# Kernel optimization log

Measured on AMD Instinct MI355X. Metric: run time of the kernel, lower is better.

The kernel has to match this reference:

```python
"""Hybrid bidirectional encoder trunk (2 layers) applied to two request groups with shared weights.

Each layer (Hymba-style parallel head groups, Conformer macaron, adaLN conditioning):
  x += 1/2 * g1 * FFN1(mod1(RMSNorm(x)))
  x += g2 * W_out[ norm_A(convmixer) || norm_B(spatial-gating mixer) ] (both from ONE W_in of mod2(RMSNorm(x)))
  x += 1/2 * g3 * FFN2(mod3(RMSNorm(x)))
then one final RMSNorm.
Inputs : x_prompt (BATCH, SEQ, D_MODEL), x_sample (DEC_BATCH, DEC_SEQ, D_MODEL),
         c_prompt (BATCH, D_MODEL), c_sample (DEC_BATCH, D_MODEL), weights.
Outputs: (y_prompt (BATCH, SEQ, D_MODEL), y_sample (DEC_BATCH, DEC_SEQ, D_MODEL)).
"""
import jax, jax.numpy as jnp
from jax import lax

D_MODEL = 1024
BATCH = 8
SEQ = 4096
DEPTH = 2
DEC_BATCH = 2
DEC_SEQ = 16384

HEAD_DIM = 64
N_HEADS_CONV = 8
N_HEADS_SG = 8
D_CONV = N_HEADS_CONV * HEAD_DIM
D_SG = N_HEADS_SG * HEAD_DIM
D_MIX = D_CONV + D_SG
D_IN = 3 * D_CONV + 2 * D_SG
CONV_WIDTH = 3
CHUNK = 128
D_FF = 2816
N_MOD = 9
EPS = 1e-6


def rms_norm(x, g):
    xf = x.astype(jnp.float32)
    y = xf * lax.rsqrt(jnp.mean(xf * xf, axis=-1, keepdims=True) + EPS)
    return (y * g.astype(jnp.float32)).astype(x.dtype)


def layer_norm(x, g):
    xf = x.astype(jnp.float32)
    mu = jnp.mean(xf, axis=-1, keepdims=True)
    d = xf - mu
    y = d * lax.rsqrt(jnp.mean(d * d, axis=-1, keepdims=True) + EPS)
    return (y * g.astype(jnp.float32)).astype(x.dtype)


def swiglu(h, w1, w2):
    gate, up = jnp.split(h @ w1, 2, axis=-1)
    return (jax.nn.silu(gate) * up) @ w2


def centred_depthwise_conv3(h, w):
    hp = jnp.pad(h, ((0, 0), (1, 1), (0, 0)))
    return hp[:, :-2] * w[0] + hp[:, 1:-1] * w[1] + hp[:, 2:] * w[2]


def token_mixing(h, w_in, conv_w, sg_norm_g, sg_ws, sg_bs, grp_norm_g, w_out):
    bsz, seq, _ = h.shape
    z = h @ w_in
    b_gate = z[..., :D_CONV]
    c_gate = z[..., D_CONV:2 * D_CONV]
    x_in = z[..., 2 * D_CONV:3 * D_CONV]
    uv = jax.nn.gelu(z[..., 3 * D_CONV:], approximate=False)
    y_a = b_gate * centred_depthwise_conv3(c_gate * x_in, conv_w)
    u, v = uv[..., :D_SG], uv[..., D_SG:]
    v = layer_norm(v, sg_norm_g)
    vc = v.reshape(bsz, seq // CHUNK, CHUNK, N_HEADS_SG, HEAD_DIM)
    sv = jnp.einsum('hpq,bnqhd->bnphd', sg_ws, vc) + sg_bs.T[None, None, :, :, None]
    y_b = u * sv.reshape(bsz, seq, D_SG)
    y = jnp.concatenate([rms_norm(y_a, grp_norm_g[:D_CONV]),
                         rms_norm(y_b, grp_norm_g[D_CONV:])], axis=-1)
    return y @ w_out


def trunk(x, c, ada_w, ada_b, norm_g, ffn_w1, ffn_w2, mix_w_in, conv_w,
          sg_norm_g, sg_ws, sg_bs, grp_norm_g, mix_w_out, final_g):
    bsz = x.shape[0]
    sc = jax.nn.silu(c)
    for l in range(DEPTH):
        mod = (sc @ ada_w[l] + ada_b[l]).reshape(bsz, N_MOD, 1, D_MODEL)

        def modulate(t, k):
            return rms_norm(t, norm_g[l, k]) * (1 + mod[:, 3 * k + 1]) + mod[:, 3 * k]

        x = x + 0.5 * mod[:, 2] * swiglu(modulate(x, 0), ffn_w1[l, 0], ffn_w2[l, 0])
        x = x + mod[:, 5] * token_mixing(modulate(x, 1), mix_w_in[l], conv_w[l], sg_norm_g[l],
                                         sg_ws[l], sg_bs[l], grp_norm_g[l], mix_w_out[l])
        x = x + 0.5 * mod[:, 8] * swiglu(modulate(x, 2), ffn_w1[l, 1], ffn_w2[l, 1])
    return rms_norm(x, final_g)


def setup_inputs(seed: int = 0) -> dict:
    key = jax.random.key(seed)
    ks = jax.random.split(key, 20)
    f32 = jnp.float32
    nrm = lambda k, s, sc: jax.random.normal(k, s, f32) * sc
    return {
        "x_prompt": nrm(ks[0], (BATCH, SEQ, D_MODEL), 1.0),
        "x_sample": nrm(ks[1], (DEC_BATCH, DEC_SEQ, D_MODEL), 1.0),
        "c_prompt": nrm(ks[2], (BATCH, D_MODEL), 1.0),
        "c_sample": nrm(ks[3], (DEC_BATCH, D_MODEL), 1.0),
        "ada_w": nrm(ks[4], (DEPTH, D_MODEL, N_MOD * D_MODEL), 0.5 * D_MODEL ** -0.5),
        "ada_b": nrm(ks[5], (DEPTH, N_MOD * D_MODEL), 0.01),
        "norm_g": 1.0 + nrm(ks[6], (DEPTH, 3, D_MODEL), 0.02),
        "ffn_w1": nrm(ks[7], (DEPTH, 2, D_MODEL, 2 * D_FF), D_MODEL ** -0.5),
        "ffn_w2": nrm(ks[8], (DEPTH, 2, D_FF, D_MODEL), D_FF ** -0.5),
        "mix_w_in": nrm(ks[9], (DEPTH, D_MODEL, D_IN), D_MODEL ** -0.5),
        "conv_w": nrm(ks[10], (DEPTH, CONV_WIDTH, D_CONV), CONV_WIDTH ** -0.5),
        "sg_norm_g": 1.0 + nrm(ks[11], (DEPTH, D_SG), 0.02),
        "sg_ws": nrm(ks[12], (DEPTH, N_HEADS_SG, CHUNK, CHUNK), CHUNK ** -0.5),
        "sg_bs": 1.0 + nrm(ks[13], (DEPTH, N_HEADS_SG, CHUNK), 0.01),
        "grp_norm_g": 1.0 + nrm(ks[14], (DEPTH, D_MIX), 0.02),
        "mix_w_out": nrm(ks[15], (DEPTH, D_MIX, D_MODEL), D_MIX ** -0.5),
        "final_g": 1.0 + nrm(ks[16], (D_MODEL,), 0.02),
    }


def reference(x_prompt, x_sample, c_prompt, c_sample, ada_w, ada_b, norm_g, ffn_w1, ffn_w2,
              mix_w_in, conv_w, sg_norm_g, sg_ws, sg_bs, grp_norm_g, mix_w_out, final_g):
    y_prompt = trunk(x_prompt, c_prompt, ada_w, ada_b, norm_g, ffn_w1, ffn_w2, mix_w_in, conv_w,
                     sg_norm_g, sg_ws, sg_bs, grp_norm_g, mix_w_out, final_g)
    y_sample = trunk(x_sample, c_sample, ada_w, ada_b, norm_g, ffn_w1, ffn_w2, mix_w_in, conv_w,
                     sg_norm_g, sg_ws, sg_bs, grp_norm_g, mix_w_out, final_g)
    return (y_prompt, y_sample)
```

## Files before the change

kernel.hip:

```cpp
#include <hip/hip_runtime.h>
#include <hip/hip_cooperative_groups.h>
#include <cstdio>
#include <cstdint>
namespace cg = cooperative_groups;

#ifndef MK_ONE_LAUNCH
#define MK_ONE_LAUNCH 1
#endif

constexpr int D = 1024, FF = 2816, NUP = 2 * FF, DIN = 2560, ZW = 2048;
constexpr int MTOT = 65536, MP = 32768;
constexpr int NBATCH = 10, NMOD = 9 * D;
constexpr float EPS = 1e-6f;
constexpr int NWAVES = 8, NTHREADS = 512;
constexpr int NPHASES = 25;

constexpr size_t MiB = 1u << 20;
constexpr size_t WS_MOD = 1 * MiB;
constexpr size_t WS_GM = 2 * MiB;
constexpr size_t WS_SV = 3 * MiB;
constexpr size_t WS_RSS = 5 * MiB;
constexpr size_t WS_VST = 9 * MiB;
constexpr size_t WS_WSG = 13 * MiB;
constexpr size_t WS_W1T = 14 * MiB;
constexpr size_t WS_W2T = 58 * MiB;
constexpr size_t WS_WINT = 80 * MiB;
constexpr size_t WS_WOUTT = 90 * MiB;
constexpr size_t WS_XG = 94 * MiB;
constexpr size_t WS_ZH = 222 * MiB;
constexpr size_t WS_END = 478 * MiB;
constexpr int SV_LAYER = NBATCH * (NUP + DIN + NUP);

constexpr int LDS_BYTES = 147456;

namespace pg8 {
#define PG8_LAS __attribute__((address_space(3)))
typedef unsigned short bf16_t;
typedef short bf16x8 __attribute__((ext_vector_type(8)));
typedef float f32x4 __attribute__((ext_vector_type(4)));
typedef float f32x2 __attribute__((ext_vector_type(2)));
typedef unsigned u32x4 __attribute__((ext_vector_type(4)));
typedef unsigned u32x2 __attribute__((ext_vector_type(2)));
constexpr int BM = 256, BK = 64, HALF = 128, HTB = HALF * BK * 2, STAGE_BYTES = 8 * HTB, NXCD = 8, WGM = 8;

__host__ __device__ __forceinline__ int lds_byte(int r, int c) { const int st = (r >> 4) * 2 + (c >> 5), rr = r & 15, cc = c & 31, ob = rr * 64 + cc * 2; return st * 1024 + (ob ^ (((ob >> 9) & 1) << 5)); }
__host__ __device__ __forceinline__ void stage_rc(int b, int& R, int& C) { const int st = b / 1024, sb = b % 1024, swz = sb ^ (((sb >> 9) & 1) << 5); R = (st >> 1) * 16 + swz / 64; C = (st & 1) * 32 + (swz % 64) / 2; }
__host__ __device__ __forceinline__ int perm32(int rho) { const int n = rho >> 4, i = rho & 15; return 8 * (i >> 2) + 4 * n + (i & 3); }

struct Unit { int pm, pn; };
struct Gemm { const bf16_t* A; const bf16_t* Bt; int M, N, K, lda; };

struct StaticOrder {
    int nM, nN, nwg, G, c;
    __host__ __device__ void init(int M, int N, int G_, int c_) { nM = M / BM; nN = N / BM; nwg = nM * nN; G = G_; c = c_; }
    __host__ __device__ bool next(int i, Unit& u) const {
        const long L = (long)i * G + c; if (L >= nwg) return false;
        int wgid = (int)L; { const int q = nwg / NXCD, r = nwg % NXCD, xcd = wgid % NXCD, off = wgid / NXCD; wgid = (xcd < r ? xcd * (q + 1) : r * (q + 1) + (xcd - r) * q) + off; }
        const int nig = WGM * nN, gid = wgid / nig, fm = gid * WGM, gsz = (nM - fm) < WGM ? (nM - fm) : WGM;
        u.pm = fm + ((wgid % nig) % gsz); u.pn = (wgid % nig) / gsz; return true;
    }
};

__device__ __forceinline__ unsigned cvt_pk_bf16(float lo, float hi) { unsigned r; asm volatile("v_cvt_pk_bf16_f32 %0, %1, %2" : "=v"(r) : "v"(lo), "v"(hi)); return r; }
__device__ __forceinline__ f32x2 gelu_pk(f32x2 v) {
    const f32x2 av = __builtin_elementwise_abs(v), d = av * 0.2316418882f + 1.0f;
    f32x2 t; t.x = __builtin_amdgcn_rcpf(d.x); t.y = __builtin_amdgcn_rcpf(d.y);
    f32x2 q = t * 0.5307027145f + (-0.7265760135f); q = q * t + 0.7107068705f; q = q * t + (-0.142248368f); q = q * t + 0.127414796f; q = q * t;
    const f32x2 s = (v * v) * (-0.72134752044f);
    f32x2 e; e.x = __builtin_amdgcn_exp2f(s.x); e.y = __builtin_amdgcn_exp2f(s.y);
    const f32x2 m = v * (q * e), r = v - m;
    f32x2 o; o.x = v.x < 0.f ? m.x : r.x; o.y = v.y < 0.f ? m.y : r.y; return o;
}
__device__ __forceinline__ f32x4 gelu4(f32x4 v) { const f32x2 a = gelu_pk((f32x2){v[0], v[1]}), b = gelu_pk((f32x2){v[2], v[3]}); return (f32x4){a.x, a.y, b.x, b.y}; }
__device__ __forceinline__ float silu1(float g) { return g * __builtin_amdgcn_rcpf(1.0f + __builtin_amdgcn_exp2f(-1.4426950409f * g)); }

template <class Epi, class Sched, bool ALIGN_EPI, bool SP2>
__device__ __forceinline__ void gemm_phase(PG8_LAS unsigned char* lds, const Gemm g, const Sched& S, const Epi& E) {
    int tid = threadIdx.x; asm volatile("" : "+v"(tid));
    const int wid = __builtin_amdgcn_readfirstlane(tid >> 6), lane = tid & 63, wr = wid >> 2, wc = wid & 3, fr = lane & 15, fq = lane >> 4;
    const int K = g.K, nt = K / BK, lda = g.lda;
    unsigned voffA[2], voffB[2];
#pragma unroll
    for (int i = 0; i < 2; ++i) { int R, C; stage_rc(tid * 16 + i * 8192, R, C); const int Rb = Epi::PERM ? ((R & ~31) + perm32(R & 31)) : R;
        voffA[i] = (unsigned)(R * lda + C) * 2u; voffB[i] = (unsigned)(Rb * K + C) * 2u; }
    const size_t kstep = (size_t)(BK * 2);
    const size_t hstepA = (size_t)HALF * lda * 2, hstepB = (size_t)HALF * K * 2;
    const size_t tstepA = 2 * hstepA, tstepB = 2 * hstepB;
    const unsigned ldsw = (unsigned)wid * 1024u;
// ... 74 lines not shown
        }
        if constexpr (ALIGN_EPI) { if (wr == 0) PG8_BAR; }
        E(acc, cur, wr, wc, fr, fq);
        if (!has_next) break;
#pragma unroll
        for (int a = 0; a < 2; ++a)
#pragma unroll
            for (int b = 0; b < 2; ++b)
#pragma unroll
                for (int m = 0; m < 4; ++m)
#pragma unroll
                    for (int n = 0; n < 2; ++n) acc[a][b][m][n] = (f32x4){0.f, 0.f, 0.f, 0.f};
        cur = nxt; cA = nA; cB = nB; ++ui;
        if constexpr (ALIGN_EPI) { if (wr == 1) PG8_BAR; }
    }
    PG8_WAIT_V(0);
    if constexpr (!ALIGN_EPI) { if (wr == 0) PG8_BAR; }
    PG8_BAR;
#undef PG8_SA
#undef PG8_SB
#undef PG8_STAGE
#undef PG8_LDA
#undef PG8_LDB
#undef PG8_MMA
#undef PG8_WAIT_V
#undef PG8_WAIT_L
#undef PG8_BAR
#undef PG8_SCHED
}
}

using pg8::bf16_t; using pg8::f32x4; using pg8::f32x2; using pg8::u32x4; using pg8::u32x2; using pg8::bf16x8; using pg8::cvt_pk_bf16;
#define LAS __attribute__((address_space(3)))

__device__ __forceinline__ int batch_of(int r) { return r < MP ? (r >> 12) : 8 + ((r - MP) >> 14); }
__device__ __forceinline__ float wave_sum(float v) {
#pragma unroll
    for (int o = 1; o < 64; o <<= 1) v += __shfl_xor(v, o);
    return v;
}
__device__ __forceinline__ float bf_lo(unsigned w) { return __uint_as_float(w << 16); }
__device__ __forceinline__ float bf_hi(unsigned w) { return __uint_as_float(w & 0xffff0000u); }
__device__ __forceinline__ float row_rstd(const float* rss, int row, int fq) {
    const f32x4 p = *(const f32x4*)(rss + (size_t)row * 16 + 4 * fq);
    float s = (p[0] + p[1]) + (p[2] + p[3]);
    s += __shfl_xor(s, 16); s += __shfl_xor(s, 32);
    return rsqrtf(s * (1.0f / D) + EPS);
}

struct EpiUp {
    static constexpr bool PERM = true;
    bf16_t* H; const float* rss; const float* S; int rowbase;
    __device__ __forceinline__ void operator()(const f32x4 (&acc)[2][2][4][2], const pg8::Unit& u, int wr, int wc, int fr_, int fq_) const {
        int lane_ = threadIdx.x & 63; asm volatile("" : "+v"(lane_)); const int fr = lane_ & 15, fq = lane_ >> 4;
        const int lrow0 = u.pm * 256 + wr * 64 + fr;
        const int b = batch_of(rowbase + u.pm * 256);
        const float* Sb = S + (size_t)b * NUP + u.pn * 256 + wc * 32 + 8 * fq;
        f32x4 sv[2][2];
#pragma unroll
        for (int bj = 0; bj < 2; ++bj)
#pragma unroll
            for (int n = 0; n < 2; ++n) sv[bj][n] = *(const f32x4*)(Sb + bj * 128 + 4 * n);
        const int hcol = u.pn * 128 + wc * 32 + 8 * fq;
#pragma unroll
        for (int ai = 0; ai < 2; ++ai)
#pragma unroll
            for (int m = 0; m < 4; ++m) {
                const int lr = lrow0 + ai * 128 + m * 16;
                const float rs = row_rstd(rss, rowbase + lr, fq);
                const f32x4 g0 = acc[ai][0][m][0] * rs + sv[0][0], g1 = acc[ai][0][m][1] * rs + sv[0][1];
                const f32x4 u0 = acc[ai][1][m][0] * rs + sv[1][0], u1 = acc[ai][1][m][1] * rs + sv[1][1];
                f32x4 h0, h1;
#pragma unroll
                for (int j = 0; j < 4; ++j) { h0[j] = pg8::silu1(g0[j]) * u0[j]; h1[j] = pg8::silu1(g1[j]) * u1[j]; }
                u32x4 w; w.x = cvt_pk_bf16(h0[0], h0[1]); w.y = cvt_pk_bf16(h0[2], h0[3]); w.z = cvt_pk_bf16(h1[0], h1[1]); w.w = cvt_pk_bf16(h1[2], h1[3]);
                *(u32x4*)(H + (size_t)lr * FF + hcol) = w;
            }
    }
};

struct EpiRes {
    static constexpr bool PERM = false;
    const float* xp; const float* xs; int first;
    float* out; bf16_t* xg; float* rss; const float* gate; const float* gm; float coef; int rowbase;
    __device__ __forceinline__ void operator()(const f32x4 (&acc)[2][2][4][2], const pg8::Unit& u, int wr, int wc, int fr_, int fq_) const {
        int lane_ = threadIdx.x & 63; asm volatile("" : "+v"(lane_)); const int fr = lane_ & 15, fq = lane_ >> 4;
        const int grow0 = rowbase + u.pm * 256 + wr * 64 + fr;
        const int b = batch_of(rowbase + u.pm * 256);
        const int col0 = u.pn * 256 + wc * 32 + 4 * fq;
        const float* gp = gate + (size_t)b * NMOD + col0;
        f32x4 gv[2][2], mv[2][2];
#pragma unroll
        for (int bj = 0; bj < 2; ++bj)
#pragma unroll
            for (int n = 0; n < 2; ++n) { gv[bj][n] = *(const f32x4*)(gp + bj * 128 + n * 16) * coef;
                mv[bj][n] = gm ? *(const f32x4*)(gm + b * D + col0 + bj * 128 + n * 16) : (f32x4){0.f, 0.f, 0.f, 0.f}; }
#pragma unroll
        for (int ai = 0; ai < 2; ++ai)
#pragma unroll
            for (int m = 0; m < 4; ++m) {
                const int grow = grow0 + ai * 128 + m * 16;
                const float* rp = first ? (grow < MP ? xp + (size_t)grow * D : xs + (size_t)(grow - MP) * D) : out + (size_t)grow * D;
                float ss = 0.f;
#pragma unroll
                for (int bj = 0; bj < 2; ++bj)
#pragma unroll
                    for (int n = 0; n < 2; ++n) {
                        const int c = col0 + bj * 128 + n * 16;
                        const f32x4 xi = *(const f32x4*)(rp + c);
                        const f32x4 xo = xi + gv[bj][n] * acc[ai][bj][m][n];
                        *(f32x4*)(out + (size_t)grow * D + c) = xo;
                        ss += (xo[0] * xo[0] + xo[1] * xo[1]) + (xo[2] * xo[2] + xo[3] * xo[3]);
                        if (gm) { const f32x4 o = xo * mv[bj][n]; u32x2 w; w.x = cvt_pk_bf16(o[0], o[1]); w.y = cvt_pk_bf16(o[2], o[3]); *(u32x2*)(xg + (size_t)grow * D + c) = w; }
                    }
                ss += __shfl_xor(ss, 16); ss += __shfl_xor(ss, 32);
                if (fq == 0) rss[(size_t)grow * 16 + u.pn * 4 + wc] = ss;
                asm volatile("" ::: "memory");
            }
    }
};

struct EpiMixIn {
    static constexpr bool PERM = true;
    bf16_t* Z; const float* rss; const float* S; float* vst;
    __device__ __forceinline__ void operator()(const f32x4 (&acc)[2][2][4][2], const pg8::Unit& u, int wr, int wc, int fr_, int fq_) const {
        int lane_ = threadIdx.x & 63; asm volatile("" : "+v"(lane_)); const int fr = lane_ & 15, fq = lane_ >> 4;
        const int row0 = u.pm * 256 + wr * 64 + fr;
        const int b = batch_of(u.pm * 256);
        const float* Sb = S + (size_t)b * DIN + u.pn * 256 + wc * 32 + 8 * fq;
        f32x4 sv[2][2];
#pragma unroll
        for (int bj = 0; bj < 2; ++bj)
#pragma unroll
            for (int n = 0; n < 2; ++n) sv[bj][n] = *(const f32x4*)(Sb + bj * 128 + 4 * n);
        const int pn = u.pn;
        const int lc = wc * 32 + 8 * fq;
#pragma unroll
        for (int ai = 0; ai < 2; ++ai)
#pragma unroll
            for (int m = 0; m < 4; ++m) {
                const int row = row0 + ai * 128 + m * 16;
                const float rs = row_rstd(rss, row, fq);
                f32x4 v00 = acc[ai][0][m][0] * rs + sv[0][0], v01 = acc[ai][0][m][1] * rs + sv[0][1];
                f32x4 v10 = acc[ai][1][m][0] * rs + sv[1][0], v11 = acc[ai][1][m][1] * rs + sv[1][1];
                bf16_t* zr = Z + (size_t)row * ZW;
                if (pn >= 2 && pn < 6) {
                    const f32x4 o0 = v00 * v10, o1 = v01 * v11;
                    u32x4 w; w.x = cvt_pk_bf16(o0[0], o0[1]); w.y = cvt_pk_bf16(o0[2], o0[3]); w.z = cvt_pk_bf16(o1[0], o1[1]); w.w = cvt_pk_bf16(o1[2], o1[3]);
                    *(u32x4*)(zr + 1024 + (pn - 2) * 128 + lc) = w;
                } else {
                    int cbase = pn * 256;
                    if (pn >= 6) {
                        v00 = pg8::gelu4(v00); v01 = pg8::gelu4(v01); v10 = pg8::gelu4(v10); v11 = pg8::gelu4(v11);
                        cbase = pn < 8 ? 512 + (pn - 6) * 256 : 1536 + (pn - 8) * 256;
                    }
                    u32x4 w0, w1;
                    w0.x = cvt_pk_bf16(v00[0], v00[1]); w0.y = cvt_pk_bf16(v00[2], v00[3]); w0.z = cvt_pk_bf16(v01[0], v01[1]); w0.w = cvt_pk_bf16(v01[2], v01[3]);
                    w1.x = cvt_pk_bf16(v10[0], v10[1]); w1.y = cvt_pk_bf16(v10[2], v10[3]); w1.z = cvt_pk_bf16(v11[0], v11[1]); w1.w = cvt_pk_bf16(v11[2], v11[3]);
                    *(u32x4*)(zr + cbase + lc) = w0;
                    *(u32x4*)(zr + cbase + 128 + lc) = w1;
                    if (pn >= 8) {
                        const f32x4 s4 = (v00 + v01) + (v10 + v11);
                        const f32x4 q4 = (v00 * v00 + v01 * v01) + (v10 * v10 + v11 * v11);
                        float s1 = (s4[0] + s4[1]) + (s4[2] + s4[3]), s2 = (q4[0] + q4[1]) + (q4[2] + q4[3]);
                        s1 += __shfl_xor(s1, 16); s1 += __shfl_xor(s1, 32); s2 += __shfl_xor(s2, 16); s2 += __shfl_xor(s2, 32);
                        if (fq == 0) *(f32x2*)(vst + (size_t)row * 16 + ((pn - 8) * 4 + wc) * 2) = (f32x2){s1, s2};
                    }
                }
            }
    }
};

struct Args {
    const float* xp; const float* xs; const float* cp; const float* cs; const float* ada_w; const float* ada_b; const float* norm_g;
    const float* ffn_w1; const float* ffn_w2; const float* mix_w_in; const float* conv_w; const float* sg_norm_g; const float* sg_ws;
    const float* sg_bs; const float* grp_g; const float* mix_w_out; const float* final_g;
    float* out; unsigned char* ws; int ph_lo, ph_hi;
};

__device__ __forceinline__ unsigned f2bf(float f) { unsigned u = __float_as_uint(f); return (u + 0x7fffu + ((u >> 16) & 1u)) >> 16; }
__device__ __forceinline__ unsigned pk2(float lo, float hi) { return f2bf(lo) | (f2bf(hi) << 16); }

__device__ __forceinline__ int map_col(int mode, int s) {
    if (mode == 1) { const int bj = s >= FF ? 1 : 0, h = s - bj * FF; return 256 * (h >> 7) + 128 * bj + (h & 127); }
    if (mode == 2) { if (s >= 512 && s < 1024) { const int q = s - 512; return 512 + 256 * (q >> 7) + (q & 127); }
                     if (s >= 1024 && s < 1536) { const int q = s - 1024; return 512 + 256 * (q >> 7) + 128 + (q & 127); } }
    return s;
}
__device__ __forceinline__ void transpose_item(const float* W, int K, int N, bf16_t* WT, int mode, LAS float* scr, int item, int lane) {
    const int nblk = N / 32, kb = item / nblk, nb = item % nblk, k0 = 64 * kb, n0 = 32 * nb, dn0 = map_col(mode, n0);
#pragma unroll 8
    for (int i = 0; i < 32; ++i) { const int kk = 2 * i + (lane >> 5); scr[kk * 33 + (lane & 31)] = W[(size_t)(k0 + kk) * N + n0 + (lane & 31)]; }
    asm volatile("s_waitcnt lgkmcnt(0)" ::: "memory");
    const int c = lane & 7;
#pragma unroll
    for (int j = 0; j < 4; ++j) { const int n = (lane >> 3) + 8 * j; const LAS float* s = scr + (8 * c) * 33 + n;
        u32x4 o; o.x = pk2(s[0 * 33], s[1 * 33]); o.y = pk2(s[2 * 33], s[3 * 33]); o.z = pk2(s[4 * 33], s[5 * 33]); o.w = pk2(s[6 * 33], s[7 * 33]);
        *(u32x4*)(WT + (size_t)(dn0 + n) * K + k0 + 8 * c) = o; }
    asm volatile("s_waitcnt lgkmcnt(0)" ::: "memory");
// ... 39 lines not shown
    }
    { const f32x4* src = (const f32x4*)a.sg_ws; u32x2* dst = (u32x2*)(a.ws + WS_WSG);
      for (int i = bid * NTHREADS + tid; i < 2 * 8 * 128 * 128 / 4; i += G * NTHREADS) { const f32x4 v = src[i]; u32x2 w; w.x = pk2(v[0], v[1]); w.y = pk2(v[2], v[3]); dst[i] = w; } }
}

__device__ __forceinline__ void phase_p0b(const Args& a, LAS unsigned char* lds, int bid, int G) {
    int tid = threadIdx.x; asm volatile("" : "+v"(tid)); const int lane = tid & 63, wave = tid >> 6;
    const float* mod = (const float*)(a.ws + WS_MOD);
    float* gmt = (float*)(a.ws + WS_GM);
    for (int i = bid * NTHREADS + tid; i < 6 * NBATCH * D; i += G * NTHREADS) {
        const int d = i & 1023, b = (i >> 10) % NBATCH, lk = i / (NBATCH * D), l = lk / 3, k = lk % 3;
        gmt[i] = a.norm_g[(l * 3 + k) * D + d] * (1.0f + mod[((size_t)l * NBATCH + b) * NMOD + (3 * k + 1) * D + d]);
    }
    const int gw = bid * NWAVES + wave, NGW = G * NWAVES;
    LAS float* sh = (LAS float*)lds;
    for (int lk = 0; lk < 6; ++lk) {
        const int l = lk / 3, k = lk % 3;
        const int Nk = (k == 1) ? DIN : NUP;
        const bf16_t* WT = (k == 1) ? (const bf16_t*)(a.ws + WS_WINT) + (size_t)l * DIN * D : (const bf16_t*)(a.ws + WS_W1T) + (size_t)(l * 2 + (k == 2 ? 1 : 0)) * NUP * D;
        float* Sout = (float*)(a.ws + WS_SV) + (size_t)l * SV_LAYER + (k == 0 ? 0 : (k == 1 ? NBATCH * NUP : NBATCH * (NUP + DIN)));
        __syncthreads();
        for (int i = tid; i < NBATCH * D; i += NTHREADS) { const int b = i >> 10, d = i & 1023; sh[i] = mod[((size_t)l * NBATCH + b) * NMOD + (3 * k) * D + d]; }
        __syncthreads();
        for (int p = gw; p < Nk; p += NGW) {
            const u32x4 w0 = *(const u32x4*)(WT + (size_t)p * D + 8 * lane), w1 = *(const u32x4*)(WT + (size_t)p * D + 512 + 8 * lane);
            float wf[16];
#pragma unroll
            for (int j = 0; j < 4; ++j) { wf[2 * j] = bf_lo(w0[j]); wf[2 * j + 1] = bf_hi(w0[j]); wf[8 + 2 * j] = bf_lo(w1[j]); wf[8 + 2 * j + 1] = bf_hi(w1[j]); }
            float res = 0.f;
#pragma unroll
            for (int b = 0; b < NBATCH; ++b) {
                const LAS f32x4* s0 = (const LAS f32x4*)(sh + b * D + 8 * lane); const LAS f32x4* s1 = (const LAS f32x4*)(sh + b * D + 512 + 8 * lane);
                const f32x4 a0 = s0[0], a1 = s0[1], a2 = s1[0], a3 = s1[1];
                float s = 0.f;
#pragma unroll
                for (int j = 0; j < 4; ++j) s += a0[j] * wf[j] + a1[j] * wf[4 + j] + a2[j] * wf[8 + j] + a3[j] * wf[12 + j];
                s = wave_sum(s);
                if (lane == b) res = s;
            }
            if (lane < NBATCH) Sout[(size_t)lane * Nk + p] = res;
        }
    }
    const float* gm0 = nullptr; (void)gm0;
    bf16_t* xg = (bf16_t*)(a.ws + WS_XG); float* rss = (float*)(a.ws + WS_RSS);
    for (int r = gw; r < MTOT; r += NGW) {
        const int b = batch_of(r);
        const float* xr = r < MP ? a.xp + (size_t)r * D : a.xs + (size_t)(r - MP) * D;
        float ss = 0.f; f32x4 v[4];
#pragma unroll
        for (int j = 0; j < 4; ++j) { v[j] = *(const f32x4*)(xr + 4 * lane + 256 * j); ss += (v[j][0] * v[j][0] + v[j][1] * v[j][1]) + (v[j][2] * v[j][2] + v[j][3] * v[j][3]); }
        ss = wave_sum(ss);
        if (lane < 16) rss[(size_t)r * 16 + lane] = lane == 0 ? ss : 0.f;
#pragma unroll
        for (int j = 0; j < 4; ++j) { const int d = 4 * lane + 256 * j;
            const f32x4 g = *(const f32x4*)(a.norm_g + d); const f32x4 sc = *(const f32x4*)(mod + (size_t)b * NMOD + D + d);
            const f32x4 o = v[j] * (g * (sc + 1.0f));
            u32x2 w; w.x = cvt_pk_bf16(o[0], o[1]); w.y = cvt_pk_bf16(o[2], o[3]); *(u32x2*)(xg + (size_t)r * D + d) = w; }
    }
}

__device__ __forceinline__ void phase_final(const Args& a, int bid, int G) {
    int tid = threadIdx.x; asm volatile("" : "+v"(tid)); const int lane = tid & 63, wave = tid >> 6;
    const int gw = bid * NWAVES + wave, NGW = G * NWAVES;
    const float* rss = (const float*)(a.ws + WS_RSS);
    f32x4 fg[4];
#pragma unroll
    for (int j = 0; j < 4; ++j) fg[j] = *(const f32x4*)(a.final_g + 4 * lane + 256 * j);
    for (int r = gw; r < MTOT; r += NGW) {
        float s = rss[(size_t)r * 16 + (lane & 15)];
        s += __shfl_xor(s, 1); s += __shfl_xor(s, 2); s += __shfl_xor(s, 4); s += __shfl_xor(s, 8);
        const float rs = rsqrtf(s * (1.0f / D) + EPS);
        float* xr = a.out + (size_t)r * D;
#pragma unroll
        for (int j = 0; j < 4; ++j) { f32x4 v = *(const f32x4*)(xr + 4 * lane + 256 * j); v = v * rs * fg[j]; *(f32x4*)(xr + 4 * lane + 256 * j) = v; }
    }
}

__device__ __forceinline__ bool seq_start(int t) { return t < MP ? (t & 4095) == 0 : (t & 16383) == 0; }
__device__ __forceinline__ void unpack8(const u32x4 w, float (&f)[8]) {
#pragma unroll
    for (int j = 0; j < 4; ++j) { f[2 * j] = bf_lo(w[j]); f[2 * j + 1] = bf_hi(w[j]); }
}
constexpr int VT_LD = 136;
__device__ __forceinline__ void phase_mixer(const Args& a, LAS unsigned char* lds, int l, int bid, int G) {
    int tid = threadIdx.x; asm volatile("" : "+v"(tid));
    const int lane = tid & 63, wave = __builtin_amdgcn_readfirstlane(tid >> 6), fr = lane & 15, fq = lane >> 4;
    bf16_t* Z = (bf16_t*)(a.ws + WS_ZH);
    const float* vst = (const float*)(a.ws + WS_VST);
    const float* convw = a.conv_w + (size_t)l * 3 * 512;
    const float* sgn = a.sg_norm_g + (size_t)l * 512;
    const bf16_t* wsg = (const bf16_t*)(a.ws + WS_WSG) + (size_t)l * 8 * 128 * 128;
    const float* sgb = a.sg_bs + (size_t)l * 8 * 128;
    const float* gg = a.grp_g + (size_t)l * 1024;
    LAS f32x2* st = (LAS f32x2*)lds;
    LAS bf16_t* vT = (LAS bf16_t*)(lds + 1024);
    for (int ch = bid; ch < MTOT / 128; ch += G) {
        const int r0 = ch * 128;
        if (tid < 128) {
            const f32x4* p = (const f32x4*)(vst + (size_t)(r0 + tid) * 16); float s1 = 0.f, s2 = 0.f;
#pragma unroll
            for (int i = 0; i < 4; ++i) { const f32x4 v = p[i]; s1 += v[0] + v[2]; s2 += v[1] + v[3]; }
            const float mean = s1 * (1.0f / 512.0f); const float var = fmaxf(s2 * (1.0f / 512.0f) - mean * mean, 0.f);
            st[tid] = (f32x2){mean, rsqrtf(var + EPS)};
        }
        {
            const int t0 = r0 + 16 * wave, c0 = 8 * lane;
            float w0[8], w1[8], w2[8], g8[8];
#pragma unroll
            for (int j = 0; j < 8; ++j) { w0[j] = convw[c0 + j]; w1[j] = convw[512 + c0 + j]; w2[j] = convw[1024 + c0 + j]; g8[j] = gg[c0 + j]; }
            float prev[8], cur[8], nxt[8];
            { u32x4 w = (u32x4){0u, 0u, 0u, 0u}; if (!seq_start(t0)) w = *(const u32x4*)(Z + (size_t)(t0 - 1) * ZW + 1024 + c0); unpack8(w, prev); }
            { const u32x4 w = *(const u32x4*)(Z + (size_t)t0 * ZW + 1024 + c0); unpack8(w, cur); }
#pragma unroll 4
            for (int i = 0; i < 16; ++i) {
                const int t = t0 + i;
                { u32x4 w = (u32x4){0u, 0u, 0u, 0u}; if (!(t + 1 >= MTOT || seq_start(t + 1))) w = *(const u32x4*)(Z + (size_t)(t + 1) * ZW + 1024 + c0); unpack8(w, nxt); }
                float bg[8]; { const u32x4 w = *(const u32x4*)(Z + (size_t)t * ZW + c0); unpack8(w, bg); }
                float y[8]; float ss = 0.f;
#pragma unroll
                for (int j = 0; j < 8; ++j) { y[j] = bg[j] * (w0[j] * prev[j] + w1[j] * cur[j] + w2[j] * nxt[j]); ss += y[j] * y[j]; }
                ss = wave_sum(ss);
                const float rs = rsqrtf(ss * (1.0f / 512.0f) + EPS);
                u32x4 o;
                o.x = cvt_pk_bf16(y[0] * rs * g8[0], y[1] * rs * g8[1]); o.y = cvt_pk_bf16(y[2] * rs * g8[2], y[3] * rs * g8[3]);
                o.z = cvt_pk_bf16(y[4] * rs * g8[4], y[5] * rs * g8[5]); o.w = cvt_pk_bf16(y[6] * rs * g8[6], y[7] * rs * g8[7]);
                *(u32x4*)(Z + (size_t)t * ZW + c0) = o;
#pragma unroll
                for (int j = 0; j < 8; ++j) { prev[j] = cur[j]; cur[j] = nxt[j]; }
            }
        }
        __syncthreads();
        f32x4 acc[8][4];
        float ss = 0.f;
        const int prow = 16 * wave + fr;
#pragma unroll
        for (int h = 0; h < 8; ++h) {
            LAS bf16_t* vb = vT + (h & 1) * 64 * VT_LD;
#pragma unroll
            for (int i = 0; i < 2; ++i) {
                const int q = (tid >> 3) + 64 * i, dc = tid & 7;
                const u32x4 w = *(const u32x4*)(Z + (size_t)(r0 + q) * ZW + 1536 + h * 64 + dc * 8);
                float f[8]; unpack8(w, f);
                const f32x2 ms = st[q];
                const f32x4 ga = *(const f32x4*)(sgn + h * 64 + dc * 8), gb = *(const f32x4*)(sgn + h * 64 + dc * 8 + 4);
#pragma unroll
                for (int j = 0; j < 8; ++j) { const float gj = j < 4 ? ga[j] : gb[j - 4]; const float vn = (f[j] - ms.x) * ms.y * gj; vb[(dc * 8 + j) * VT_LD + q] = (bf16_t)f2bf(vn); }
            }
            bf16x8 wf[4];
#pragma unroll
            for (int ks = 0; ks < 4; ++ks) wf[ks] = *(const bf16x8*)(wsg + ((size_t)(h * 128 + prow)) * 128 + fq * 8 + 32 * ks);
            __syncthreads();
#pragma unroll
            for (int nd = 0; nd < 4; ++nd) {
                f32x4 c = (f32x4){0.f, 0.f, 0.f, 0.f};
#pragma unroll
                for (int ks = 0; ks < 4; ++ks) {
                    const bf16x8 vf = *(const LAS bf16x8*)(vb + (16 * nd + fr) * VT_LD + fq * 8 + 32 * ks);
                    c = __builtin_amdgcn_mfma_f32_16x16x32_bf16(vf, wf[ks], c, 0, 0, 0);
                }
                const float bias = sgb[h * 128 + prow];
                const u32x2 uw = *(const u32x2*)(Z + (size_t)(r0 + prow) * ZW + 512 + h * 64 + 16 * nd + 4 * fq);
                f32x4 y; y[0] = bf_lo(uw.x) * (c[0] + bias); y[1] = bf_hi(uw.x) * (c[1] + bias); y[2] = bf_lo(uw.y) * (c[2] + bias); y[3] = bf_hi(uw.y) * (c[3] + bias);
                ss += (y[0] * y[0] + y[1] * y[1]) + (y[2] * y[2] + y[3] * y[3]);
                acc[h][nd] = y;
            }
        }
        ss += __shfl_xor(ss, 16); ss += __shfl_xor(ss, 32);
        const float rs = rsqrtf(ss * (1.0f / 512.0f) + EPS);
#pragma unroll
        for (int h = 0; h < 8; ++h)
#pragma unroll
            for (int nd = 0; nd < 4; ++nd) {
                const int c = h * 64 + 16 * nd + 4 * fq;
                const f32x4 g = *(const f32x4*)(gg + 512 + c);
                const f32x4 o = acc[h][nd] * rs * g;
                u32x2 w; w.x = cvt_pk_bf16(o[0], o[1]); w.y = cvt_pk_bf16(o[2], o[3]);
                *(u32x2*)(Z + (size_t)(r0 + prow) * ZW + 512 + c) = w;
            }
        __syncthreads();
    }
}

__global__ void __launch_bounds__(NTHREADS, 2) fwd_megakernel(Args a) {
    extern __shared__ __attribute__((aligned(16))) unsigned char lds_raw[];
    LAS unsigned char* lds = (LAS unsigned char*)lds_raw;
    const int G = gridDim.x, bid = blockIdx.x;
    unsigned char* ws = a.ws;
    for (int ph = a.ph_lo; ph < a.ph_hi; ++ph) {
        if (ph == 0) phase_p0a(a, lds, bid, G);
        else if (ph == 1) phase_p0b(a, lds, bid, G);
        else if (ph == NPHASES - 1) phase_final(a, bid, G);
        else {
            const int q = ph - 2, l = q / 11, s = q % 11;
            const float* mod_l = (const float*)(ws + WS_MOD) + (size_t)l * NBATCH * NMOD;
            const float* gmt = (const float*)(ws + WS_GM);
            const float* svl = (const float*)(ws + WS_SV) + (size_t)l * SV_LAYER;
            float* rss = (float*)(ws + WS_RSS);
            bf16_t* xg = (bf16_t*)(ws + WS_XG);
            bf16_t* zh = (bf16_t*)(ws + WS_ZH);
            if (s == 5) phase_mixer(a, lds, l, bid, G);
            else if (s == 4) {
                pg8::Gemm g{xg, (const bf16_t*)(ws + WS_WINT) + (size_t)l * DIN * D, MTOT, DIN, D, D};
                pg8::StaticOrder S; S.init(MTOT, DIN, G, bid);
                EpiMixIn E{zh, rss, svl + NBATCH * NUP, (float*)(ws + WS_VST)};
                pg8::gemm_phase<EpiMixIn, pg8::StaticOrder, true, true>(lds, g, S, E);
            } else if (s == 6) {
                pg8::Gemm g{zh, (const bf16_t*)(ws + WS_WOUTT) + (size_t)l * D * D, MTOT, D, D, ZW};
                pg8::StaticOrder S; S.init(MTOT, D, G, bid);
                EpiRes E{a.xp, a.xs, 0, a.out, xg, rss, mod_l + 5 * D, gmt + (size_t)(l * 3 + 2) * NBATCH * D, 1.0f, 0};
                pg8::gemm_phase<EpiRes, pg8::StaticOrder, true, true>(lds, g, S, E);
            } else {
                const int f = s >= 7 ? 1 : 0, s2 = f ? s - 7 : s, half = s2 >> 1, rowbase = half * MP;
                if ((s2 & 1) == 0) {
                    pg8::Gemm g{xg + (size_t)rowbase * D, (const bf16_t*)(ws + WS_W1T) + (size_t)(l * 2 + f) * NUP * D, MP, NUP, D, D};
                    pg8::StaticOrder S; S.init(MP, NUP, G, bid);
                    EpiUp E{zh, rss, svl + (f ? NBATCH * (NUP + DIN) : 0), rowbase};
                    pg8::gemm_phase<EpiUp, pg8::StaticOrder, true, true>(lds, g, S, E);
                } else {
                    pg8::Gemm g{zh, (const bf16_t*)(ws + WS_W2T) + (size_t)(l * 2 + f) * D * FF, MP, D, FF, FF};
                    pg8::StaticOrder S; S.init(MP, D, G, bid);
                    const float* gmn = f == 0 ? gmt + (size_t)(l * 3 + 1) * NBATCH * D : (l == 0 ? gmt + (size_t)3 * NBATCH * D : nullptr);
                    EpiRes E{a.xp, a.xs, (l == 0 && f == 0) ? 1 : 0, a.out, xg, rss, mod_l + (f ? 8 : 2) * D, gmn, 0.5f, rowbase};
                    pg8::gemm_phase<EpiRes, pg8::StaticOrder, true, true>(lds, g, S, E);
                }
            }
        }
        if (ph + 1 < a.ph_hi) cg::this_grid().sync();
    }
}

extern "C" void kernel_launch(void* const* d_in, const int* in_sizes, int n_in, void* d_out, int out_size, void* d_ws, size_t ws_size, hipStream_t stream) {
    static int grid = 0;
    if (grid == 0) {
        if (n_in != 17 || out_size != MTOT * D || ws_size < WS_END) { fprintf(stderr, "kernel_launch: unexpected shapes (n_in %d out %d ws %zu)\n", n_in, out_size, ws_size); grid = -1; return; }
        int dev = 0, cus = 0, per_cu = 0;
        hipGetDevice(&dev);
        hipDeviceGetAttribute(&cus, hipDeviceAttributeMultiprocessorCount, dev);
        if (hipFuncSetAttribute((const void*)fwd_megakernel, hipFuncAttributeMaxDynamicSharedMemorySize, LDS_BYTES) != hipSuccess) { fprintf(stderr, "kernel_launch: hipFuncSetAttribute failed\n"); grid = -1; return; }
        if (hipOccupancyMaxActiveBlocksPerMultiprocessor(&per_cu, (const void*)fwd_megakernel, NTHREADS, LDS_BYTES) != hipSuccess || per_cu < 1) { fprintf(stderr, "kernel_launch: occupancy query says %d\n", per_cu); per_cu = 1; }
        (void)hipGetLastError();
        grid = cus * per_cu;
        fprintf(stderr, "kernel_launch: grid %d (cus %d x %d)\n", grid, cus, per_cu);
    }
    if (grid < 0) return;
    Args a{};
    a.xp = (const float*)d_in[0]; a.xs = (const float*)d_in[1]; a.cp = (const float*)d_in[2]; a.cs = (const float*)d_in[3];
    a.ada_w = (const float*)d_in[4]; a.ada_b = (const float*)d_in[5]; a.norm_g = (const float*)d_in[6]; a.ffn_w1 = (const float*)d_in[7];
    a.ffn_w2 = (const float*)d_in[8]; a.mix_w_in = (const float*)d_in[9]; a.conv_w = (const float*)d_in[10]; a.sg_norm_g = (const float*)d_in[11];
    a.sg_ws = (const float*)d_in[12]; a.sg_bs = (const float*)d_in[13]; a.grp_g = (const float*)d_in[14]; a.mix_w_out = (const float*)d_in[15];
    a.final_g = (const float*)d_in[16];
    a.out = (float*)d_out; a.ws = (unsigned char*)d_ws;
#if MK_ONE_LAUNCH
    a.ph_lo = 0; a.ph_hi = NPHASES;
    void* args[] = {&a};
    hipError_t e = hipLaunchCooperativeKernel((const void*)fwd_megakernel, dim3(grid), dim3(NTHREADS), args, LDS_BYTES, stream);
    if (e != hipSuccess) fprintf(stderr, "cooperative launch failed: %s (grid %d)\n", hipGetErrorString(e), grid);
#else
    for (int ph = 0; ph < NPHASES; ++ph) {
        a.ph_lo = ph; a.ph_hi = ph + 1;
        hipLaunchKernelGGL(fwd_megakernel, dim3(grid), dim3(NTHREADS), LDS_BYTES, stream, a);
    }
#endif
}
```

Before: 6.895 ms.

## Replace cooperative grid sync with hierarchical per-XCD atomic barrier, add phase probes

Replaces cg::this_grid().sync() between megakernel phases with a custom two-level barrier. Blocks first count arrivals within each XCD, then one leader per XCD joins a top-level counter, with sleep-based spinning and a timeout escape. The barrier words live at the start of the workspace, which is zeroed by a memset before each launch, and the first sync still uses the cooperative grid sync to register block counts. It also adds compile-time probe modes that repeat selected phases with stores suppressed, for timing; these are off by default.

```diff
diff --git a/kernel.hip b/kernel.hip
--- a/kernel.hip
+++ b/kernel.hip
@@ -4,6 +4,9 @@
 #include <cstdint>
 namespace cg = cooperative_groups;
 
+#ifndef MK_PROBE
+#define MK_PROBE 0
+#endif
 #ifndef MK_ONE_LAUNCH
 #define MK_ONE_LAUNCH 1
 #endif
@@ -244,7 +247,7 @@
 struct EpiRes {
     static constexpr bool PERM = false;
     const float* xp; const float* xs; int first;
-    float* out; bf16_t* xg; float* rss; const float* gate; const float* gm; float coef; int rowbase;
+    float* out; bf16_t* xg; float* rss; const float* gate; const float* gm; float coef; int rowbase; int dostore;
     __device__ __forceinline__ void operator()(const f32x4 (&acc)[2][2][4][2], const pg8::Unit& u, int wr, int wc, int fr_, int fq_) const {
         int lane_ = threadIdx.x & 63; asm volatile("" : "+v"(lane_)); const int fr = lane_ & 15, fq = lane_ >> 4;
         const int grow0 = rowbase + u.pm * 256 + wr * 64 + fr;
@@ -271,12 +274,12 @@
                         const int c = col0 + bj * 128 + n * 16;
                         const f32x4 xi = *(const f32x4*)(rp + c);
                         const f32x4 xo = xi + gv[bj][n] * acc[ai][bj][m][n];
-                        *(f32x4*)(out + (size_t)grow * D + c) = xo;
+                        if (dostore) *(f32x4*)(out + (size_t)grow * D + c) = xo;
                         ss += (xo[0] * xo[0] + xo[1] * xo[1]) + (xo[2] * xo[2] + xo[3] * xo[3]);
-                        if (gm) { const f32x4 o = xo * mv[bj][n]; u32x2 w; w.x = cvt_pk_bf16(o[0], o[1]); w.y = cvt_pk_bf16(o[2], o[3]); *(u32x2*)(xg + (size_t)grow * D + c) = w; }
+                        if (gm && dostore) { const f32x4 o = xo * mv[bj][n]; u32x2 w; w.x = cvt_pk_bf16(o[0], o[1]); w.y = cvt_pk_bf16(o[2], o[3]); *(u32x2*)(xg + (size_t)grow * D + c) = w; }
                     }
                 ss += __shfl_xor(ss, 16); ss += __shfl_xor(ss, 32);
-                if (fq == 0) rss[(size_t)grow * 16 + u.pn * 4 + wc] = ss;
+                if (fq == 0 && dostore) rss[(size_t)grow * 16 + u.pn * 4 + wc] = ss;
                 asm volatile("" ::: "memory");
             }
     }
@@ -482,7 +485,7 @@
     for (int j = 0; j < 4; ++j) { f[2 * j] = bf_lo(w[j]); f[2 * j + 1] = bf_hi(w[j]); }
 }
 constexpr int VT_LD = 136;
-__device__ __forceinline__ void phase_mixer(const Args& a, LAS unsigned char* lds, int l, int bid, int G) {
+__device__ __forceinline__ void phase_mixer(const Args& a, LAS unsigned char* lds, int l, int bid, int G, int dostore) {
     int tid = threadIdx.x; asm volatile("" : "+v"(tid));
     const int lane = tid & 63, wave = __builtin_amdgcn_readfirstlane(tid >> 6), fr = lane & 15, fq = lane >> 4;
     bf16_t* Z = (bf16_t*)(a.ws + WS_ZH);
@@ -524,7 +527,7 @@
                 u32x4 o;
                 o.x = cvt_pk_bf16(y[0] * rs * g8[0], y[1] * rs * g8[1]); o.y = cvt_pk_bf16(y[2] * rs * g8[2], y[3] * rs * g8[3]);
                 o.z = cvt_pk_bf16(y[4] * rs * g8[4], y[5] * rs * g8[5]); o.w = cvt_pk_bf16(y[6] * rs * g8[6], y[7] * rs * g8[7]);
-                *(u32x4*)(Z + (size_t)t * ZW + c0) = o;
+                if (dostore) *(u32x4*)(Z + (size_t)t * ZW + c0) = o;
 #pragma unroll
                 for (int j = 0; j < 8; ++j) { prev[j] = cur[j]; cur[j] = nxt[j]; }
             }
@@ -575,10 +578,72 @@
                 const f32x4 g = *(const f32x4*)(gg + 512 + c);
                 const f32x4 o = acc[h][nd] * rs * g;
                 u32x2 w; w.x = cvt_pk_bf16(o[0], o[1]); w.y = cvt_pk_bf16(o[2], o[3]);
-                *(u32x2*)(Z + (size_t)(r0 + prow) * ZW + 512 + c) = w;
+                if (dostore) *(u32x2*)(Z + (size_t)(r0 + prow) * ZW + 512 + c) = w;
             }
         __syncthreads();
     }
+}
+
+
+#define XB_TMO      128
+#define XB_XCNT(j)  (256  + 64 * (j))
+#define XB_XSUB(j)  (1280 + 64 * (j))
+#define XB_XGEN(j)  (2304 + 64 * (j))
+#define XB_TOP      3328
+#define XB_TOPGEN   3392
+#define XCD_BAR_WORDS 3456
+#define XB_SPIN_CAP (1u << 20)
+__device__ __forceinline__ unsigned xb_ld(unsigned* p)              { return __hip_atomic_load(p, __ATOMIC_RELAXED, __HIP_MEMORY_SCOPE_AGENT); }
+__device__ __forceinline__ unsigned xb_add(unsigned* p, unsigned v) { return __hip_atomic_fetch_add(p, v, __ATOMIC_RELAXED, __HIP_MEMORY_SCOPE_AGENT); }
+__device__ __forceinline__ unsigned xb_xcc_id() { return (unsigned)__builtin_amdgcn_s_getreg((3 << 11) | 20) & 0xFu; }
+#define XB_SPIN(cond, bar) do { unsigned _sp = 0; while (cond) { __builtin_amdgcn_s_sleep(1); \
+    if ((++_sp & 255u) == 0u) { if (xb_ld(&(bar)[XB_TMO])) break; if (_sp > XB_SPIN_CAP) { atomicAdd(&(bar)[XB_TMO], 1u); break; } } } } while (0)
+struct XcdBarrier { unsigned* bar; unsigned x; volatile LAS unsigned* st; };
+__device__ __forceinline__ XcdBarrier xcd_barrier_post(unsigned* bar, volatile LAS unsigned* st) {
+    XcdBarrier b; b.bar = bar; b.x = xb_xcc_id(); b.st = st;
+    if (threadIdx.x == 0) (void)xb_add(&bar[XB_XCNT(b.x)], 1u);
+    return b;
+}
+__device__ __forceinline__ void xcd_barrier_complete(unsigned* bar, unsigned x, unsigned& nloc, unsigned& nx) {
+    const unsigned G = gridDim.x * gridDim.y * gridDim.z;
+    unsigned sum, cnt, mine, sp = 0u;
+    for (;;) {
+        sum = 0u; cnt = 0u; mine = 0u;
+#pragma unroll
+        for (unsigned j = 0; j < 16; ++j) { const unsigned c = xb_ld(&bar[XB_XCNT(j)]); sum += c; cnt += (c > 0u) ? 1u : 0u; mine = (j == x) ? c : mine; }
+        if (sum == G) break;
+        __builtin_amdgcn_s_sleep(1);
+        if ((++sp & 255u) == 0u) { if (xb_ld(&bar[XB_TMO])) break; if (sp > XB_SPIN_CAP) { atomicAdd(&bar[XB_TMO], 1u); break; } }
+    }
+    nloc = mine > 0u ? mine : 1u; nx = cnt > 0u ? cnt : 1u;
+}
+__device__ __forceinline__ void xcd_barrier(const XcdBarrier& b) {
+    asm volatile("s_waitcnt vmcnt(0)" ::: "memory");
+    __syncthreads();
+    if (threadIdx.x == 0) {
+        unsigned* bar = b.bar;
+        __builtin_amdgcn_s_waitcnt(0);
+        unsigned nloc = b.st[0], nx = b.st[1];
+        if (nloc == 0u) { xcd_barrier_complete(bar, b.x, nloc, nx); b.st[0] = nloc; b.st[1] = nx; }
+        const unsigned old = xb_add(&bar[XB_XSUB(b.x)], 1u);
+        const unsigned gen = old / nloc;
+        if (old + 1u == (gen + 1u) * nloc) {
+            __builtin_amdgcn_fence(__ATOMIC_RELEASE, "agent");
+            asm volatile("s_waitcnt vmcnt(0)" ::: "memory");
+            const unsigned og = xb_add(&bar[XB_TOP], 1u);
+            const unsigned tg = og / nx;
+            if (og + 1u == (tg + 1u) * nx) xb_add(&bar[XB_TOPGEN], 1u);
+            else XB_SPIN(xb_ld(&bar[XB_TOPGEN]) == tg, bar);
+            __builtin_amdgcn_fence(__ATOMIC_ACQUIRE, "agent");
+            xb_add(&bar[XB_XGEN(b.x)], 1u);
+            asm volatile("s_waitcnt vmcnt(0)" ::: "memory");
+        } else {
+            XB_SPIN(xb_ld(&bar[XB_XGEN(b.x)]) == gen, bar);
+            __builtin_amdgcn_fence(__ATOMIC_ACQUIRE, "agent");
+            asm volatile("s_waitcnt vmcnt(0)" ::: "memory");
+        }
+    }
+    __syncthreads();
 }
 
 __global__ void __launch_bounds__(NTHREADS, 2) fwd_megakernel(Args a) {
@@ -586,7 +651,28 @@
     LAS unsigned char* lds = (LAS unsigned char*)lds_raw;
     const int G = gridDim.x, bid = blockIdx.x;
     unsigned char* ws = a.ws;
+    volatile LAS unsigned* bst = (volatile LAS unsigned*)(lds + 131072 + 512);
+    if (threadIdx.x < 2) bst[threadIdx.x] = 0u;
+    __syncthreads();
+    XcdBarrier xbar; xbar.bar = (unsigned*)ws; xbar.x = 0; xbar.st = bst;
+    if (a.ph_hi - a.ph_lo > 1) xbar = xcd_barrier_post((unsigned*)ws, bst);
+#define GRID_SYNC(first) do { if (first) cg::this_grid().sync(); else xcd_barrier(xbar); } while (0)
     for (int ph = a.ph_lo; ph < a.ph_hi; ++ph) {
+        int nrep = 1;
+#if MK_PROBE == 1
+        if (ph <= 1) nrep = 2;
+#elif MK_PROBE == 2
+        if (ph >= 2 && ph < NPHASES - 1) { const int s_ = (ph - 2) % 11; if (s_ == 0 || s_ == 2 || s_ == 7 || s_ == 9) nrep = 2; }
+#elif MK_PROBE == 5
+        if (ph >= 2 && ph < NPHASES - 1) { const int s_ = (ph - 2) % 11; if (s_ == 5) nrep = 2; }
+#elif MK_PROBE == 6
+        if (ph >= 2 && ph < NPHASES - 1) { const int s_ = (ph - 2) % 11; if (s_ == 1 || s_ == 3 || s_ == 6 || s_ == 8 || s_ == 10) nrep = 2; }
+#elif MK_PROBE == 4
+        if (ph >= 2 && ph < NPHASES - 1) { const int s_ = (ph - 2) % 11; if (s_ == 4) nrep = 2; }
+#endif
+        asm volatile("" : "+s"(nrep));
+        for (int rep = 0; rep < nrep; ++rep) {
+        int dostore = (rep + 1 == nrep) ? 1 : 0; dostore = __builtin_amdgcn_readfirstlane(dostore);
         if (ph == 0) phase_p0a(a, lds, bid, G);
         else if (ph == 1) phase_p0b(a, lds, bid, G);
         else if (ph == NPHASES - 1) phase_final(a, bid, G);
@@ -598,7 +684,7 @@
             float* rss = (float*)(ws + WS_RSS);
             bf16_t* xg = (bf16_t*)(ws + WS_XG);
             bf16_t* zh = (bf16_t*)(ws + WS_ZH);
-            if (s == 5) phase_mixer(a, lds, l, bid, G);
+            if (s == 5) phase_mixer(a, lds, l, bid, G, dostore);
             else if (s == 4) {
                 pg8::Gemm g{xg, (const bf16_t*)(ws + WS_WINT) + (size_t)l * DIN * D, MTOT, DIN, D, D};
                 pg8::StaticOrder S; S.init(MTOT, DIN, G, bid);
@@ -607,7 +693,7 @@
             } else if (s == 6) {
                 pg8::Gemm g{zh, (const bf16_t*)(ws + WS_WOUTT) + (size_t)l * D * D, MTOT, D, D, ZW};
                 pg8::StaticOrder S; S.init(MTOT, D, G, bid);
-                EpiRes E{a.xp, a.xs, 0, a.out, xg, rss, mod_l + 5 * D, gmt + (size_t)(l * 3 + 2) * NBATCH * D, 1.0f, 0};
+                EpiRes E{a.xp, a.xs, 0, a.out, xg, rss, mod_l + 5 * D, gmt + (size_t)(l * 3 + 2) * NBATCH * D, 1.0f, 0, dostore};
                 pg8::gemm_phase<EpiRes, pg8::StaticOrder, true, true>(lds, g, S, E);
             } else {
                 const int f = s >= 7 ? 1 : 0, s2 = f ? s - 7 : s, half = s2 >> 1, rowbase = half * MP;
@@ -620,12 +706,17 @@
                     pg8::Gemm g{zh, (const bf16_t*)(ws + WS_W2T) + (size_t)(l * 2 + f) * D * FF, MP, D, FF, FF};
                     pg8::StaticOrder S; S.init(MP, D, G, bid);
                     const float* gmn = f == 0 ? gmt + (size_t)(l * 3 + 1) * NBATCH * D : (l == 0 ? gmt + (size_t)3 * NBATCH * D : nullptr);
-                    EpiRes E{a.xp, a.xs, (l == 0 && f == 0) ? 1 : 0, a.out, xg, rss, mod_l + (f ? 8 : 2) * D, gmn, 0.5f, rowbase};
+                    EpiRes E{a.xp, a.xs, (l == 0 && f == 0) ? 1 : 0, a.out, xg, rss, mod_l + (f ? 8 : 2) * D, gmn, 0.5f, rowbase, dostore};
                     pg8::gemm_phase<EpiRes, pg8::StaticOrder, true, true>(lds, g, S, E);
                 }
             }
         }
-        if (ph + 1 < a.ph_hi) cg::this_grid().sync();
+        if (rep + 1 < nrep) GRID_SYNC(0);
+        }
+        if (ph + 1 < a.ph_hi) GRID_SYNC(ph == a.ph_lo);
+#if MK_PROBE == 3
+        if (ph + 1 < a.ph_hi) GRID_SYNC(0);
+#endif
     }
 }
 
@@ -652,6 +743,7 @@
     a.out = (float*)d_out; a.ws = (unsigned char*)d_ws;
 #if MK_ONE_LAUNCH
     a.ph_lo = 0; a.ph_hi = NPHASES;
+    if (hipMemsetAsync(d_ws, 0, XCD_BAR_WORDS * 4, stream) != hipSuccess) { fprintf(stderr, "kernel_launch: memset failed\n"); return; }
     void* args[] = {&a};
     hipError_t e = hipLaunchCooperativeKernel((const void*)fwd_megakernel, dim3(grid), dim3(NTHREADS), args, LDS_BYTES, stream);
     if (e != hipSuccess) fprintf(stderr, "cooperative launch failed: %s (grid %d)\n", hipGetErrorString(e), grid);
```

Measured after the change: 6.526 ms. 5.4% less time.
